# Kernel optimization log

Hardware: AMD Instinct MI355X
Metric: run time of the kernel (lower is better)

## Reference

```python
import math, functools
import jax, jax.numpy as jnp
from jax import lax

D_MODEL = 2048
BATCH = 4
SEQ = 2048
DEPTH = 1
DEC_BATCH = 32
DEC_SEQ = 1
PAST_LEN = 8192

HEAD_DIM = 64
C_MIX = D_MODEL
N_ATT_HEADS = C_MIX // (2 * HEAD_DIM)
N_RW_HEADS = C_MIX // (2 * HEAD_DIM)
C_ATT = N_ATT_HEADS * HEAD_DIM
C_RW = N_RW_HEADS * HEAD_DIM
DIL_WINDOWS = (128, 512, 2048)
DIL_RATES = (1, 4, 16)
MAX_WINDOW = max(DIL_WINDOWS)
Q_BLOCK = 128
ATT_SCALE = HEAD_DIM ** -0.5
W_LORA = 64
A_LORA = 64
G_LORA = 160
C_SHIFT = 3 * C_RW + W_LORA + A_LORA + G_LORA
C_IN = 3 * C_ATT + C_SHIFT
D_FF = 256 * ((8 * D_MODEL // 3 + 255) // 256)
CONV_W = 3
NORM_EPS = 1e-6
LNX_EPS = HEAD_DIM * 1e-5


def rms_norm(x, g, eps=NORM_EPS):
    xf = x.astype(jnp.float32)
    y = xf * lax.rsqrt(jnp.mean(xf * xf, axis=-1, keepdims=True) + eps)
    return (y * g.astype(jnp.float32)).astype(x.dtype)


def _softmax_av(s, vals, spec):
    m = jnp.max(s, axis=-1, keepdims=True)
    e = jnp.exp(s - m)
    den = jnp.sum(e, axis=-1, keepdims=True)
    o = jnp.einsum(spec, e / den, vals.astype(jnp.float32))
    return o, (m + jnp.log(den))[..., 0]


def _mix_branches(outs, lses):
    wts = jax.nn.softmax(jnp.stack(lses, 0), axis=0)
    return jnp.einsum('nbth,nbthe->bthe', wts, jnp.stack(outs, 0))


def _dilated_branch_prompt(q, k, v, rate, n_back):
    B, S, H, E = q.shape
    L = S // rate
    qb = math.gcd(L, Q_BLOCK)
    nblk = L // qb
    qr = q.reshape(B, nblk, qb, rate, H, E)
    pad = ((0, 0), (n_back, 0), (0, 0), (0, 0), (0, 0))
    kp = jnp.pad(k.reshape(B, L, rate, H, E), pad)
    vp = jnp.pad(v.reshape(B, L, rate, H, E), pad)
    idx = jnp.arange(nblk)[:, None] * qb + jnp.arange(qb + n_back)[None, :]
    kb = kp[:, idx]
    vb = vp[:, idx]
    s = jnp.einsum('bnqrhe,bnkrhe->bnrhqk', qr, kb, preferred_element_type=jnp.float32) * ATT_SCALE
    i = jnp.arange(qb)[:, None]
    c = jnp.arange(qb + n_back)[None, :]
    blk = jnp.arange(nblk)[:, None, None]
    mask = (c >= i) & (c <= i + n_back) & (blk * qb + c >= n_back)
    s = jnp.where(mask[None, :, None, None], s, -jnp.inf)
    o, lse = _softmax_av(s, vb, 'bnrhqk,bnkrhe->bnqrhe')
    o = o.reshape(B, S, H, E)
    lse = lse.transpose(0, 1, 4, 2, 3).reshape(B, S, H)
    return o, lse


def dilated_attention_prompt(q, k, v):
    outs, lses = [], []
    for win, rate in zip(DIL_WINDOWS, DIL_RATES):
        o, lse = _dilated_branch_prompt(q, k, v, rate, win // rate)
        outs.append(o)
        lses.append(lse)
    return _mix_branches(outs, lses).astype(q.dtype)


def dilated_attention_sample(q, k, v, k_cache, v_cache):
    T = q.shape[1]
    W = k_cache.shape[1]
    k_all = jnp.concatenate([k_cache.astype(k.dtype), k], axis=1)
    v_all = jnp.concatenate([v_cache.astype(v.dtype), v], axis=1)
    outs, lses = [], []
    for win, rate in zip(DIL_WINDOWS, DIL_RATES):
        n_back = win // rate
        idx = W + jnp.arange(T)[:, None] - rate * jnp.arange(n_back + 1)[None, :]
        valid = idx >= 0
        idx = jnp.maximum(idx, 0)
        kg = k_all[:, idx]
        vg = v_all[:, idx]
        s = jnp.einsum('bthe,btkhe->bhtk', q, kg, preferred_element_type=jnp.float32) * ATT_SCALE
        s = jnp.where(valid[None, None], s, -jnp.inf)
        o, lse = _softmax_av(s, vg, 'bhtk,btkhe->bthe')
        outs.append(o)
        lses.append(lse.transpose(0, 2, 1))
    return _mix_branches(outs, lses).astype(q.dtype)


def rwkv7_group(cols, prev_cols, wkv0, rw_mu, rw_w0, rw_w_up, rw_a0, rw_a_up, rw_g_up,
                rw_k_k, rw_k_a, rw_r_k, rw_lnx_w, rw_lnx_b):
    f32 = jnp.float32
    B, T, _ = cols.shape
    H, E = N_RW_HEADS, HEAD_DIM
    shifted = jnp.concatenate([prev_cols.astype(cols.dtype), cols[:, :-1]], axis=1)
    xs = cols + rw_mu * (shifted - cols)
    r, k, v, wd, ad, gd = jnp.split(
        xs, [C_RW, 2 * C_RW, 3 * C_RW, 3 * C_RW + W_LORA, 3 * C_RW + W_LORA + A_LORA], axis=-1)
    w = -jax.nn.softplus(-(rw_w0 + jnp.tanh(wd) @ rw_w_up).astype(f32)) - 0.5
    decay = jnp.exp(-jnp.exp(w)).reshape(B, T, H, E)
    a = jax.nn.sigmoid((rw_a0 + ad @ rw_a_up).astype(f32)).reshape(B, T, H, E)
    g = jax.nn.sigmoid(gd) @ rw_g_up
    hs = lambda t: t.astype(f32).reshape(B, T, H, E)
    kh, rh, vh = hs(k), hs(r), hs(v)
    kk = kh * rw_k_k.astype(f32).reshape(H, E)
    kk = kk / jnp.maximum(jnp.linalg.norm(kk, axis=-1, keepdims=True), 1e-12)
    k_eff = kh * (1.0 + (a - 1.0) * rw_k_a.astype(f32).reshape(H, E))
    a_vec = -kk
    b_vec = kk * a

    def step(S, inp):
        rt, wt, kt, vt, at, bt = inp
        sa = jnp.einsum('bhij,bhj->bhi', S, at)
        S = S * wt[:, :, None, :] + sa[..., None] * bt[:, :, None, :] + vt[..., None] * kt[:, :, None, :]
        return S, jnp.einsum('bhij,bhj->bhi', S, rt)

    tm = lambda t: jnp.moveaxis(t, 1, 0)
    S_T, ys = lax.scan(step, wkv0.astype(f32), (tm(rh), tm(decay), tm(k_eff), tm(vh), tm(a_vec), tm(b_vec)))
    y = jnp.moveaxis(ys, 0, 1)
    mean = jnp.mean(y, axis=-1, keepdims=True)
    var = jnp.mean(jnp.square(y - mean), axis=-1, keepdims=True)
    yn = (y - mean) * lax.rsqrt(var + LNX_EPS) * rw_lnx_w.astype(f32).reshape(H, E) + rw_lnx_b.astype(f32).reshape(H, E)
    bonus = jnp.sum(rh * k_eff * rw_r_k.astype(f32).reshape(H, E), axis=-1, keepdims=True) * vh
    out = (yn + bonus).reshape(B, T, C_RW).astype(cols.dtype) * g
    return out, cols[:, -1:], S_T


def decoder_layer(x, attend, rw_prev, wkv0, ffn_prev, norm_mix_g, w_in, att_out_g, rw_mu, rw_w0, rw_w_up,
                  rw_a0, rw_a_up, rw_g_up, rw_k_k, rw_k_a, rw_r_k, rw_lnx_w, rw_lnx_b, w_o,
                  norm_ffn_g, ffn_w_up, ffn_conv_w, ffn_conv_b, ffn_w_down):
    B, T, _ = x.shape
    H, E = N_ATT_HEADS, HEAD_DIM
    h = rms_norm(x, norm_mix_g)
    p = h @ w_in
    q = p[..., :C_ATT].reshape(B, T, H, E)
    k = p[..., C_ATT:2 * C_ATT].reshape(B, T, H, E)
    v = p[..., 2 * C_ATT:3 * C_ATT].reshape(B, T, H, E)
    o_att = attend(q, k, v)
    o_att = rms_norm(o_att, att_out_g.reshape(H, E)).reshape(B, T, C_ATT)
    o_rw, rw_last, wkv_T = rwkv7_group(p[..., 3 * C_ATT:], rw_prev, wkv0, rw_mu, rw_w0, rw_w_up, rw_a0,
                                       rw_a_up, rw_g_up, rw_k_k, rw_k_a, rw_r_k, rw_lnx_w, rw_lnx_b)
    x = x + jnp.concatenate([o_att, o_rw], axis=-1) @ w_o
    h2 = rms_norm(x, norm_ffn_g)
    u = h2 @ ffn_w_up
    up = jnp.concatenate([ffn_prev.astype(u.dtype), u], axis=1)
    c = ffn_conv_b + sum(ffn_conv_w[j] * up[:, j:j + T] for j in range(CONV_W))
    gate, val = jnp.split(c, 2, axis=-1)
    x = x + (jax.nn.silu(gate) * val) @ ffn_w_down
    return x, k, v, rw_last, wkv_T, up[:, -(CONV_W - 1):]


def setup_inputs(seed: int = 0) -> dict:
    key = jax.random.key(seed)
    ks = jax.random.split(key, 28)
    win_buf = min(MAX_WINDOW, PAST_LEN)
    nrm = lambda kk, shape, scale=1.0: scale * jax.random.normal(kk, shape, jnp.float32)
    L = DEPTH
    return {
        "x_prompt": nrm(ks[0], (BATCH, SEQ, D_MODEL)),
        "x_sample": nrm(ks[1], (DEC_BATCH, DEC_SEQ, D_MODEL)),
        "cache_att_k": nrm(ks[2], (L, DEC_BATCH, win_buf, N_ATT_HEADS, HEAD_DIM)),
        "cache_att_v": nrm(ks[3], (L, DEC_BATCH, win_buf, N_ATT_HEADS, HEAD_DIM)),
        "state_rwkv_shift": nrm(ks[4], (L, DEC_BATCH, 1, C_SHIFT)),
        "state_rwkv_wkv": nrm(ks[5], (L, DEC_BATCH, N_RW_HEADS, HEAD_DIM, HEAD_DIM), 0.3),
        "state_ffn_conv": nrm(ks[6], (L, DEC_BATCH, CONV_W - 1, 2 * D_FF)),
        "norm_mix_g": 1.0 + nrm(ks[7], (L, D_MODEL), 0.02),
        "w_in": nrm(ks[8], (L, D_MODEL, C_IN), D_MODEL ** -0.5),
        "att_out_g": 1.0 + nrm(ks[9], (L, C_ATT), 0.02),
        "rw_mu": jax.random.uniform(ks[10], (L, C_SHIFT), jnp.float32),
        "rw_w0": jax.random.uniform(ks[11], (L, C_RW), jnp.float32, minval=-5.0, maxval=0.0),
        "rw_w_up": nrm(ks[12], (L, W_LORA, C_RW), 0.5 * W_LORA ** -0.5),
        "rw_a0": nrm(ks[13], (L, C_RW), 0.5),
        "rw_a_up": nrm(ks[14], (L, A_LORA, C_RW), A_LORA ** -0.5),
        "rw_g_up": nrm(ks[15], (L, G_LORA, C_RW), G_LORA ** -0.5),
        "rw_k_k": 0.85 + nrm(ks[16], (L, C_RW), 0.05),
        "rw_k_a": 1.0 + nrm(ks[17], (L, C_RW), 0.05),
        "rw_r_k": nrm(ks[18], (L, C_RW), 0.1),
        "rw_lnx_w": 1.0 + nrm(ks[19], (L, C_RW), 0.02),
        "rw_lnx_b": nrm(ks[20], (L, C_RW), 0.02),
        "w_o": nrm(ks[21], (L, C_MIX, D_MODEL), C_MIX ** -0.5),
        "norm_ffn_g": 1.0 + nrm(ks[22], (L, D_MODEL), 0.02),
        "ffn_w_up": nrm(ks[23], (L, D_MODEL, 2 * D_FF), D_MODEL ** -0.5),
        "ffn_conv_w": nrm(ks[24], (L, CONV_W, 2 * D_FF), CONV_W ** -0.5),
        "ffn_conv_b": nrm(ks[25], (L, 2 * D_FF), 0.02),
        "ffn_w_down": nrm(ks[26], (L, D_FF, D_MODEL), D_FF ** -0.5),
        "norm_final_g": 1.0 + nrm(ks[27], (D_MODEL,), 0.02),
    }


def reference(x_prompt, x_sample, cache_att_k, cache_att_v, state_rwkv_shift, state_rwkv_wkv, state_ffn_conv,
              norm_mix_g, w_in, att_out_g, rw_mu, rw_w0, rw_w_up, rw_a0, rw_a_up, rw_g_up, rw_k_k, rw_k_a,
              rw_r_k, rw_lnx_w, rw_lnx_b, w_o, norm_ffn_g, ffn_w_up, ffn_conv_w, ffn_conv_b, ffn_w_down,
              norm_final_g):
    B, S, _ = x_prompt.shape
    win_p = min(MAX_WINDOW, S)
    rw_prev_p = jnp.zeros((B, 1, C_SHIFT), x_prompt.dtype)
    wkv_p0 = jnp.zeros((B, N_RW_HEADS, HEAD_DIM, HEAD_DIM), jnp.float32)
    ffn_prev_p = jnp.zeros((B, CONV_W - 1, 2 * D_FF), x_prompt.dtype)
    xp, xs = x_prompt, x_sample
    pk, pv, prw, pwkv, pffn = [], [], [], [], []
    sk, sv, srw, swkv, sffn = [], [], [], [], []
    for l in range(DEPTH):
        lp = dict(norm_mix_g=norm_mix_g[l], w_in=w_in[l], att_out_g=att_out_g[l], rw_mu=rw_mu[l],
                  rw_w0=rw_w0[l], rw_w_up=rw_w_up[l], rw_a0=rw_a0[l], rw_a_up=rw_a_up[l], rw_g_up=rw_g_up[l],
                  rw_k_k=rw_k_k[l], rw_k_a=rw_k_a[l], rw_r_k=rw_r_k[l], rw_lnx_w=rw_lnx_w[l],
                  rw_lnx_b=rw_lnx_b[l], w_o=w_o[l], norm_ffn_g=norm_ffn_g[l], ffn_w_up=ffn_w_up[l],
                  ffn_conv_w=ffn_conv_w[l], ffn_conv_b=ffn_conv_b[l], ffn_w_down=ffn_w_down[l])
        xp, kp_, vp_, rwp, wkvp, ffp = decoder_layer(xp, dilated_attention_prompt, rw_prev_p, wkv_p0,
# ... rest of the reference not shown
```

## Files before the change

### kernel.hip

```cpp
#include <hip/hip_runtime.h>
#include <hip/hip_cooperative_groups.h>
#include <cstdio>
#include <cstdint>
#include <cstring>
namespace cg = cooperative_groups;

#define DI __device__ __forceinline__
#define LAS __attribute__((address_space(3)))
typedef unsigned short bf16_t;
typedef short bf16x8 __attribute__((ext_vector_type(8)));
typedef float f32x4 __attribute__((ext_vector_type(4)));
typedef float f32x16 __attribute__((ext_vector_type(16)));
typedef unsigned u32x4 __attribute__((ext_vector_type(4)));
typedef unsigned u32x2 __attribute__((ext_vector_type(2)));

constexpr int D = 2048, MP = 8192, MS = 32, MT = 8224, MPAD = 8448, SEQ = 2048;
constexpr int CIN = 6432, NIN = 6656, CSH = 3360, FF2 = 11264, FF = 5632;
constexpr int NLO = 3072, KLO = 384;
constexpr int NS = 16, SEGL = 128, TB = 8;
constexpr int NTHREADS = 512, NWAVES = 8;
constexpr int LDS_BYTES = 131072 + 16384;

constexpr size_t O_YP = 0;
constexpr size_t O_YS = O_YP + (size_t)MP * D;
// ... 217 lines not shown
                        { u32x2 w; w.x = cvt_pk(v[0], v[1]); w.y = cvt_pk(v[2], v[3]); *(u32x2*)(RW + (size_t)row * CSH + c) = w; }
                        if (row >= MP) *(f32x4*)(out + O_SRW + (size_t)(row - MP) * CSH + c) = v;
                        else if ((row & (SEQ - 1)) == SEQ - 1) *(f32x4*)(out + O_PRW + (size_t)(row >> 11) * CSH + c) = v;
                    }
                }
            }
        EPI_LOOP_END
    }
};
struct EpiBf {
    bf16_t* C; int ldc;
    DI void operator()(const AccT& acc, const pg8::Unit& u, int wr, int wc, int fr, int fq) const {
        const int row0 = u.pm * 256 + wr * 64 + fr, col0 = u.pn * 256 + wc * 32 + 4 * fq;
#pragma unroll
        for (int ai = 0; ai < 2; ++ai)
#pragma unroll
            for (int m = 0; m < 4; ++m) { const int row = row0 + ai * 128 + m * 16;
#pragma unroll
                for (int bj = 0; bj < 2; ++bj)
#pragma unroll
                    for (int n = 0; n < 2; ++n) { const int col = col0 + bj * 128 + n * 16; const f32x4 v = acc[ai][bj][m][n];
                        u32x2 w; w.x = cvt_pk(v[0], v[1]); w.y = cvt_pk(v[2], v[3]);
                        *(u32x2*)(C + (size_t)row * ldc + col) = w; }
                asm volatile("" ::: "memory");
            }
    }
};
struct EpiWo {
    const float *xp; const float* gf; float* X1; bf16_t* H; float* RSS;
    DI void operator()(const AccT& acc, const pg8::Unit& u, int wr, int wc, int fr, int fq) const {
        const int row0 = u.pm * 256 + wr * 64 + fr, col0 = u.pn * 256 + wc * 32 + 4 * fq;
#pragma unroll
        for (int ai = 0; ai < 2; ++ai)
#pragma unroll
            for (int m = 0; m < 4; ++m) {
                const int row = row0 + ai * 128 + m * 16; float ss = 0.f;
#pragma unroll
                for (int bj = 0; bj < 2; ++bj)
#pragma unroll
                    for (int n = 0; n < 2; ++n) {
                        const int col = col0 + bj * 128 + n * 16;
                        const f32x4 x1 = *(const f32x4*)(xp + (size_t)row * D + col) + acc[ai][bj][m][n];
                        *(f32x4*)(X1 + (size_t)row * D + col) = x1;
                        const f32x4 gg = *(const f32x4*)(gf + col);
                        u32x2 w; w.x = cvt_pk(x1[0] * gg[0], x1[1] * gg[1]); w.y = cvt_pk(x1[2] * gg[2], x1[3] * gg[3]);
                        *(u32x2*)(H + (size_t)row * D + col) = w;
                        ss += (x1[0] * x1[0] + x1[1] * x1[1]) + (x1[2] * x1[2] + x1[3] * x1[3]);
                    }
                ss += __shfl_xor(ss, 16); ss += __shfl_xor(ss, 32);
                if (fq == 0) atomic_add_f32(RSS + row, ss);
            }
    }
};
struct EpiUp {
    bf16_t* U; float* out; const float* RSS;
    DI void operator()(const AccT& acc, const pg8::Unit& u, int wr, int wc, int fr, int fq) const {
        float rs[2][4];
        { const int row0_ = u.pm * 256 + wr * 64 + fr;
#pragma unroll
          for (int ai = 0; ai < 2; ++ai)
#pragma unroll
              for (int m = 0; m < 4; ++m) rs[ai][m] = rsqrtf(RSS[row0_ + ai * 128 + m * 16] * (1.f / D) + 1e-6f); }
        EPI_LOOP_BEGIN_S
            if (row < MT) {
                u32x2 w; w.x = cvt_pk(v[0], v[1]); w.y = cvt_pk(v[2], v[3]);
                *(u32x2*)(U + (size_t)row * FF2 + col) = w;
                if (row >= MP) *(f32x4*)(out + O_SFFN + (size_t)(row - MP) * 2 * FF2 + FF2 + col) = v;
                else if ((row & (SEQ - 1)) >= SEQ - 2) *(f32x4*)(out + O_PFFN + ((size_t)(row >> 11) * 2 + ((row & (SEQ - 1)) - (SEQ - 2))) * FF2 + col) = v;
            }
        EPI_LOOP_END
    }
};
#ifndef MK_P11_SCALE
#define MK_P11_SCALE 1.0f
#endif
struct EpiDn {
    float* X1;
    DI void operator()(const AccT& acc, const pg8::Unit& u, int wr, int wc, int fr, int fq) const {
        EPI_LOOP_BEGIN
            if (row < MT) { float* p = X1 + (size_t)row * D + col; *(f32x4*)p = *(const f32x4*)p + v * MK_P11_SCALE; }
        EPI_LOOP_END
    }
};

DI void transpose_item(const float* W, int K, int N, bf16_t* WT, int ldt, float* scr, int item, int lane) {
    const int nblk = N / 32, kb = item / nblk, nb = item % nblk, k0 = 64 * kb, n0 = 32 * nb;
#pragma unroll 8
    for (int i = 0; i < 32; ++i) { const int kk = 2 * i + (lane >> 5); scr[kk * 33 + (lane & 31)] = W[(size_t)(k0 + kk) * N + n0 + (lane & 31)]; }
    __builtin_amdgcn_fence(__ATOMIC_RELEASE, "wavefront"); asm volatile("s_waitcnt lgkmcnt(0)" ::: "memory");
    const int c = lane & 7;
#pragma unroll
    for (int j = 0; j < 4; ++j) { const int n = (lane >> 3) + 8 * j; const float* s = scr + (8 * c) * 33 + n;
        u32x4 o; o.x = pk2(s[0 * 33], s[1 * 33]); o.y = pk2(s[2 * 33], s[3 * 33]); o.z = pk2(s[4 * 33], s[5 * 33]); o.w = pk2(s[6 * 33], s[7 * 33]);
        *(u32x4*)(WT + (size_t)(n0 + n) * ldt + k0 + 8 * c) = o; }
    asm volatile("s_waitcnt lgkmcnt(0)" ::: "memory");
}
DI void rms_row_bf16(const float* xrow, const float* g, bf16_t* orow, int lane) {
    const f32x4* xr = (const f32x4*)xrow + lane; const f32x4* gr = (const f32x4*)g + lane;
    f32x4 v[8]; float s = 0.f;
#pragma unroll
    for (int j = 0; j < 8; ++j) { v[j] = xr[64 * j]; s += (v[j].x * v[j].x + v[j].y * v[j].y) + (v[j].z * v[j].z + v[j].w * v[j].w); }
    const float rstd = rsqrtf(wave_sum(s) * (1.f / D) + 1e-6f);
    u32x2* o8 = (u32x2*)orow + lane;
#pragma unroll
    for (int j = 0; j < 8; ++j) { const f32x4 gg = gr[64 * j]; u32x2 w; w.x = pk2(v[j].x * rstd * gg.x, v[j].y * rstd * gg.y); w.y = pk2(v[j].z * rstd * gg.z, v[j].w * rstd * gg.w); o8[64 * j] = w; }
}
DI void rms_row_f32(const float* xrow, const float* g, float* orow, int lane) {
    const f32x4* xr = (const f32x4*)xrow + lane; const f32x4* gr = (const f32x4*)g + lane;
    f32x4 v[8]; float s = 0.f;
#pragma unroll
    for (int j = 0; j < 8; ++j) { v[j] = xr[64 * j]; s += (v[j].x * v[j].x + v[j].y * v[j].y) + (v[j].z * v[j].z + v[j].w * v[j].w); }
    const float rstd = rsqrtf(wave_sum(s) * (1.f / D) + 1e-6f);
    f32x4* o = (f32x4*)orow + lane;
#pragma unroll
    for (int j = 0; j < 8; ++j) { const f32x4 gg = gr[64 * j]; o[64 * j] = v[j] * rstd * gg; }
}
DI void zero_row_bf16(bf16_t* orow, int ncols, int lane) {
    for (int c = lane * 8; c < ncols; c += 512) *(u32x4*)(orow + c) = (u32x4){0u, 0u, 0u, 0u};
}

DI void phase_prologue(const Args& a, unsigned char* lds, int gw, int ngw, int lane, int wave) {
    unsigned char* ws = a.ws;
    float* scr = (float*)(lds + wave * 16384);
    bf16_t* Win = (bf16_t*)(ws + WS_WIN); bf16_t* Wlo = (bf16_t*)(ws + WS_WLO);
    constexpr int IT_IN = (D / 64) * (CIN / 32);
    for (int it = gw; it < IT_IN; it += ngw) transpose_item(a.in[I_WIN], D, CIN, Win, D, scr, it, lane);
    for (int r = CIN + gw; r < NIN; r += ngw) zero_row_bf16(Win + (size_t)r * D, D, lane);
    {
        const int gt = gw * 64 + lane, ngt = ngw * 64;
        for (int i = gt; i < NLO * KLO; i += ngt) {
            const int n = i / KLO, k = i % KLO; float v = 0.f;
            if (n < 1024) { if (k < 64) v = a.in[I_WUP][k * 1024 + n]; }
            else if (n < 2048) { if (k >= 64 && k < 128) v = a.in[I_AUP][(k - 64) * 1024 + (n - 1024)]; }
            else { if (k >= 128 && k < 288) v = a.in[I_GUP][(k - 128) * 1024 + (n - 2048)]; }
            Wlo[i] = (bf16_t)bf_rne(v);
        }
    }
    { float* RSS = (float*)(ws + WS_RSS); for (int i = gw * 64 + lane; i < MPAD; i += ngw * 64) RSS[i] = 0.f; }
    bf16_t* H = (bf16_t*)(ws + WS_H);
    for (int m = gw; m < MPAD; m += ngw) {
        if (m < MT) rms_row_bf16(m < MP ? a.in[I_XP] + (size_t)m * D : a.in[I_XS] + (size_t)(m - MP) * D, a.in[I_NMG], H + (size_t)m * D, lane);
        else zero_row_bf16(H + (size_t)m * D, D, lane);
    }
}


DI void convert_wo_wup(const Args& a, unsigned char* lds, int wi, int nw, int wave, int lane) {
    float* scr = (float*)(lds + wave * 16384);
    constexpr int IT_O = (D / 64) * (D / 32), IT_UP = (D / 64) * (FF2 / 32);
    for (int it = wi; it < IT_O + IT_UP; it += nw) {
        if (it < IT_O) transpose_item(a.in[I_WO], D, D, (bf16_t*)(a.ws + WS_WO), D, scr, it, lane);
        else transpose_item(a.in[I_FUP], D, FF2, (bf16_t*)(a.ws + WS_WUP), D, scr, it - IT_O, lane);
    }
}
DI void convert_wdn(const Args& a, unsigned char* lds, int wi, int nw, int wave, int lane) {
    float* scr = (float*)(lds + wave * 16384);
    constexpr int IT_DN = (FF / 64) * (D / 32);
    for (int it = wi; it < IT_DN; it += nw) transpose_item(a.in[I_FDN], FF, D, (bf16_t*)(a.ws + WS_WDN), FF, scr, it, lane);
}

DI float rw_prev_val(const Args& a, const bf16_t* RW, int m, int j) {
    if (m < MP) return (m & (SEQ - 1)) == 0 ? 0.f : bf2f(RW[(size_t)(m - 1) * CSH + j]);
    return a.in[I_SSH][(size_t)(m - MP) * CSH + j];
}
DI void lora_input_row(const Args& a, int m, int lane) {
    bf16_t* ALO = (bf16_t*)(a.ws + WS_ALO) + (size_t)m * KLO;
    if (m >= MT) { for (int c = lane; c < KLO; c += 64) ALO[c] = 0; return; }
    const bf16_t* RW = (const bf16_t*)(a.ws + WS_RW);
    const bf16_t* cur = RW + (size_t)m * CSH;
    for (int c = lane; c < KLO; c += 64) {
        float v = 0.f;
        if (c < 288) {
            const int j = 3072 + c; const float x = bf2f(cur[j]), p = rw_prev_val(a, RW, m, j); const float xs = x + a.in[I_MU][j] * (p - x);
            v = c < 64 ? 1.f - 2.f * __builtin_amdgcn_rcpf(1.f + __expf(2.f * xs)) : (c < 128 ? xs : __builtin_amdgcn_rcpf(1.f + __expf(-xs)));
        }
        ALO[c] = (bf16_t)bf_rne(v);
    }
}

DI int crow(int reg, int h) { return (reg & 3) + 8 * (reg >> 2) + 4 * h; }
typedef short s16x4 __attribute__((ext_vector_type(4)));
constexpr int VPITCH = 192;
DI void attn_prompt_unit(const Args& a, unsigned char* lds, int unit, int wave, int lane) {
    const bf16_t* Qb = (const bf16_t*)(a.ws + WS_QB); const bf16_t* Kb = (const bf16_t*)(a.ws + WS_KB); const bf16_t* Vb = (const bf16_t*)(a.ws + WS_VB);
    bf16_t* PO = (bf16_t*)(a.ws + WS_PART); float* PML = (float*)(a.ws + WS_PML);
    LAS unsigned char* img = (LAS unsigned char*)lds + wave * (32 * VPITCH);
    const int blk = unit & 63, br = (unit >> 6) % 3, bh = unit / 192, b = bh >> 4, h = bh & 15;
    const int rate = br == 0 ? 1 : (br == 1 ? 4 : 16), L = SEQ / rate, bpc = L / 32;
    const int rho = blk / bpc, l0 = (blk % bpc) * 32;
    const int r = lane & 31, hh = lane >> 5;
    const int mq = b * SEQ + rho + rate * (l0 + r);
    bf16x8 qf[4];
#pragma unroll
    for (int ks = 0; ks < 4; ++ks) qf[ks] = *(const bf16x8*)(Qb + ((size_t)bh * SEQ + rho + rate * (l0 + r)) * 64 + ks * 16 + 8 * hh);
    f32x16 o0, o1;
#pragma unroll
    for (int i = 0; i < 16; ++i) { o0[i] = 0.f; o1[i] = 0.f; }
    float mrun = -1e30f, lrun = 0.f;
    const int lq = l0 + r;
    const int c0 = l0 >= 128 ? 0 : (128 - l0) >> 5;
    const bf16_t* kbase = Kb + ((size_t)bh * SEQ + rho) * 64 + 8 * hh;
    const bf16_t* vbase = Vb + ((size_t)bh * SEQ + rho) * 64 + 8 * (lane & 7);
    bf16x8 kreg[4]; u32x4 vreg[4];
#define AT_PREFETCH(ch_) do { const int lk0_ = l0 - 128 + 32 * (ch_); \
        _Pragma("unroll") for (int ks = 0; ks < 4; ++ks) kreg[ks] = *(const bf16x8*)(kbase + (size_t)(rate * (lk0_ + r)) * 64 + ks * 16); \
// ... 331 lines not shown
    const int m = b * SEQ + seg * SEGL + sub * 32 + r;
    f32x16 acc0, acc1;
#pragma unroll
    for (int i = 0; i < 16; ++i) { acc0[i] = 0.f; acc1[i] = 0.f; }
    const bf16_t* qrow = QS + (size_t)m * 1024 + h * 64 + 8 * hh;
    const float* s0 = SST + (size_t)pair * 4096 + (size_t)r * 64 + 8 * hh; const float* s1 = s0 + 32 * 64;
#pragma unroll
    for (int ks = 0; ks < 4; ++ks) {
        const bf16x8 qf = *(const bf16x8*)(qrow + ks * 16);
        const bf16x8 a0 = cvt8(*(const f32x4*)(s0 + ks * 16), *(const f32x4*)(s0 + ks * 16 + 4));
        const bf16x8 a1 = cvt8(*(const f32x4*)(s1 + ks * 16), *(const f32x4*)(s1 + ks * 16 + 4));
        acc0 = __builtin_amdgcn_mfma_f32_32x32x16_bf16(a0, qf, acc0, 0, 0, 0);
        acc1 = __builtin_amdgcn_mfma_f32_32x32x16_bf16(a1, qf, acc1, 0, 0, 0);
    }
    const bf16_t* yl = YL + (size_t)m * 1024 + h * 64 + 4 * hh;
    float y[32]; float sum = 0.f;
#pragma unroll
    for (int rt = 0; rt < 2; ++rt)
#pragma unroll
        for (int g = 0; g < 4; ++g) { const u32x2 yw = *(const u32x2*)(yl + rt * 32 + 8 * g); const f32x4 v = {__uint_as_float(yw.x << 16), __uint_as_float(yw.x & 0xffff0000u), __uint_as_float(yw.y << 16), __uint_as_float(yw.y & 0xffff0000u)};
#pragma unroll
            for (int e = 0; e < 4; ++e) { const float yy = v[e] + (rt == 0 ? acc0[4 * g + e] : acc1[4 * g + e]); y[rt * 16 + 4 * g + e] = yy; sum += yy; } }
    sum += __shfl_xor(sum, 32);
    const float mean = sum * (1.f / 64.f);
    float vs = 0.f;
#pragma unroll
    for (int e = 0; e < 32; ++e) { y[e] -= mean; vs += y[e] * y[e]; }
    vs += __shfl_xor(vs, 32);
    const float rstd = rsqrtf(vs * (1.f / 64.f) + 64e-5f);
    const bf16_t* gb = GB + ((size_t)m * 16 + h) * 128 + 4 * hh;
    const float* lw = a.in[I_LNW] + h * 64 + 4 * hh; const float* lb = a.in[I_LNB] + h * 64 + 4 * hh;
    bf16_t* orow = O + (size_t)m * D + 1024 + h * 64 + 4 * hh;
#pragma unroll
    for (int rt = 0; rt < 2; ++rt)
#pragma unroll
        for (int g = 0; g < 4; ++g) {
            const int off = rt * 32 + 8 * g;
            const f32x4 w4 = *(const f32x4*)(lw + off), b4 = *(const f32x4*)(lb + off);
            const u32x2 gw = *(const u32x2*)(gb + off), bw = *(const u32x2*)(gb + 64 + off);
            const float gg[4] = {__uint_as_float(gw.x << 16), __uint_as_float(gw.x & 0xffff0000u), __uint_as_float(gw.y << 16), __uint_as_float(gw.y & 0xffff0000u)};
            const float bb[4] = {__uint_as_float(bw.x << 16), __uint_as_float(bw.x & 0xffff0000u), __uint_as_float(bw.y << 16), __uint_as_float(bw.y & 0xffff0000u)};
            float o[4];
#pragma unroll
            for (int e = 0; e < 4; ++e) o[e] = (y[rt * 16 + 4 * g + e] * rstd * w4[e] + b4[e] + bb[e]) * gg[e];
            u32x2 w; w.x = pk2(o[0], o[1]); w.y = pk2(o[2], o[3]);
            *(u32x2*)(orow + off) = w;
        }
}

DI void unpack8(const u32x4 w, float (&u)[8]) {
    u[0] = __uint_as_float(w.x << 16); u[1] = __uint_as_float(w.x & 0xffff0000u); u[2] = __uint_as_float(w.y << 16); u[3] = __uint_as_float(w.y & 0xffff0000u);
    u[4] = __uint_as_float(w.z << 16); u[5] = __uint_as_float(w.z & 0xffff0000u); u[6] = __uint_as_float(w.w << 16); u[7] = __uint_as_float(w.w & 0xffff0000u);
}
constexpr int CONV_NCH = (256 * NTHREADS) / (FF / 8);
DI void conv_sweep(const Args& a, int idx) {
    const int fg = idx % (FF / 8), cls = idx / (FF / 8), f = fg * 8;
    if (cls >= CONV_NCH) return;
    const bf16_t* U = (const bf16_t*)(a.ws + WS_U); bf16_t* ACT = (bf16_t*)(a.ws + WS_ACT);
    const float* cw = a.in[I_FCW]; const float* cb = a.in[I_FCB];
    float w0[2][8], w1[2][8], w2[2][8], bb[2][8];
#pragma unroll
    for (int p = 0; p < 2; ++p)
#pragma unroll
        for (int j = 0; j < 8; ++j) { const int col = p * FF + f + j; w0[p][j] = cw[col]; w1[p][j] = cw[FF2 + col]; w2[p][j] = cw[2 * FF2 + col]; bb[p][j] = cb[col]; }
    for (int mb = cls; mb < MT; mb += 3 * CONV_NCH) {
        u32x4 x0[3][2], x1[3][2], x2[3][2];
#pragma unroll
        for (int q = 0; q < 3; ++q) {
            const int m = mb + q * CONV_NCH < MT ? mb + q * CONV_NCH : mb; const bool pr = m < MP; const int t = m & (SEQ - 1);
#pragma unroll
            for (int p = 0; p < 2; ++p) {
                const bf16_t* up = U + (size_t)m * FF2 + p * FF + f;
                x0[q][p] = *(const u32x4*)up; x1[q][p] = (u32x4){0u, 0u, 0u, 0u}; x2[q][p] = (u32x4){0u, 0u, 0u, 0u};
                if (pr && t >= 1) x1[q][p] = *(const u32x4*)(up - FF2);
                if (pr && t >= 2) x2[q][p] = *(const u32x4*)(up - 2 * FF2);
            }
        }
#pragma unroll
        for (int q = 0; q < 3; ++q) {
            const int m = mb + q * CONV_NCH;
            if (m < MT) {
                const bool pr = m < MP;
                float u0[2][8], u1[2][8], u2[2][8];
#pragma unroll
                for (int p = 0; p < 2; ++p) { unpack8(x0[q][p], u0[p]); unpack8(x1[q][p], u1[p]); unpack8(x2[q][p], u2[p]); }
                if (!pr) {
#pragma unroll
                    for (int p = 0; p < 2; ++p) {
                        const float* st = a.in[I_SFFN] + (size_t)(m - MP) * 2 * FF2 + p * FF + f;
                        float* so = a.out + O_SFFN + (size_t)(m - MP) * 2 * FF2 + p * FF + f;
#pragma unroll
                        for (int j = 0; j < 8; ++j) { u2[p][j] = st[j]; u1[p][j] = st[FF2 + j]; so[j] = u1[p][j]; }
                    }
                }
                float o[8];
#pragma unroll
                for (int j = 0; j < 8; ++j) {
                    const float gt = bb[0][j] + w0[0][j] * u2[0][j] + w1[0][j] * u1[0][j] + w2[0][j] * u0[0][j];
                    const float vl = bb[1][j] + w0[1][j] * u2[1][j] + w1[1][j] * u1[1][j] + w2[1][j] * u0[1][j];
                    o[j] = gt * __builtin_amdgcn_rcpf(1.f + __expf(-gt)) * vl;
                }
                u32x4 w; w.x = pk2(o[0], o[1]); w.y = pk2(o[2], o[3]); w.z = pk2(o[4], o[5]); w.w = pk2(o[6], o[7]);
                *(u32x4*)(ACT + (size_t)m * FF + f) = w;
            }
        }
    }
}

#define XB_TMO      128
#define XB_XCNT(j)  (256  + 64 * (j))
#define XB_XSUB(j)  (1280 + 64 * (j))
#define XB_XGEN(j)  (2304 + 64 * (j))
#define XB_TOP      3328
#define XB_TOPGEN   3392
#define XCD_BAR_WORDS 3456
#define XB_SPIN_CAP (1u << 18)
DI unsigned xb_ld(unsigned* p)              { return __hip_atomic_load(p, __ATOMIC_RELAXED, __HIP_MEMORY_SCOPE_AGENT); }
DI unsigned xb_add(unsigned* p, unsigned v) { return __hip_atomic_fetch_add(p, v, __ATOMIC_RELAXED, __HIP_MEMORY_SCOPE_AGENT); }
DI unsigned xb_xcc_id() { return (unsigned)__builtin_amdgcn_s_getreg((3 << 11) | 20) & 0xFu; }
#define XB_SPIN(cond, bar) do { unsigned _sp = 0; while (cond) { __builtin_amdgcn_s_sleep(1); \
    if ((++_sp & 255u) == 0u) { if (xb_ld(&(bar)[XB_TMO])) break; if (_sp > XB_SPIN_CAP) { atomicAdd(&(bar)[XB_TMO], 1u); break; } } } } while (0)
struct XcdBarrier { unsigned* bar; unsigned x; volatile LAS unsigned* st; };
DI XcdBarrier xcd_barrier_post(unsigned* bar, volatile LAS unsigned* st) {
    XcdBarrier b; b.bar = bar; b.x = xb_xcc_id(); b.st = st;
    if (threadIdx.x == 0) (void)xb_add(&bar[XB_XCNT(b.x)], 1u);
    return b;
}
DI void xcd_barrier_complete(unsigned* bar, unsigned x, unsigned& nloc, unsigned& nx) {
    const unsigned G = gridDim.x * gridDim.y * gridDim.z;
    unsigned sum, cnt, mine, sp = 0u;
    for (;;) {
        sum = 0u; cnt = 0u; mine = 0u;
#pragma unroll
        for (unsigned j = 0; j < 16; ++j) { const unsigned c = xb_ld(&bar[XB_XCNT(j)]); sum += c; cnt += (c > 0u) ? 1u : 0u; mine = (j == x) ? c : mine; }
        if (sum == G) break;
        __builtin_amdgcn_s_sleep(1);
        if ((++sp & 255u) == 0u) { if (xb_ld(&bar[XB_TMO])) break; if (sp > XB_SPIN_CAP) { atomicAdd(&bar[XB_TMO], 1u); break; } }
    }
    nloc = mine > 0u ? mine : 1u; nx = cnt > 0u ? cnt : 1u;
}
DI void xcd_barrier(const XcdBarrier& b) {
    asm volatile("s_waitcnt vmcnt(0)" ::: "memory");
    __syncthreads();
    if (threadIdx.x == 0) {
        unsigned* bar = b.bar;
        __builtin_amdgcn_s_waitcnt(0);
        unsigned nloc = b.st[0], nx = b.st[1];
        if (nloc == 0u) { xcd_barrier_complete(bar, b.x, nloc, nx); b.st[0] = nloc; b.st[1] = nx; }
        const unsigned old = xb_add(&bar[XB_XSUB(b.x)], 1u);
        const unsigned gen = old / nloc;
        if (old + 1u == (gen + 1u) * nloc) {
            __builtin_amdgcn_fence(__ATOMIC_RELEASE, "agent");
            asm volatile("s_waitcnt vmcnt(0)" ::: "memory");
            const unsigned og = xb_add(&bar[XB_TOP], 1u);
            const unsigned tg = og / nx;
            if (og + 1u == (tg + 1u) * nx) xb_add(&bar[XB_TOPGEN], 1u);
            else XB_SPIN(xb_ld(&bar[XB_TOPGEN]) == tg, bar);
            __builtin_amdgcn_fence(__ATOMIC_ACQUIRE, "agent");
            xb_add(&bar[XB_XGEN(b.x)], 1u);
// ... 67 lines not shown
        pg8::Gemm g{(const bf16_t*)(ws + WS_H), (const bf16_t*)(ws + WS_WIN), MPAD, NIN, D}; pg8::StaticOrder S; S.init(MPAD, NIN, G, bid);
        EpiIn E{(bf16_t*)(ws + WS_QB), (bf16_t*)(ws + WS_KB), (bf16_t*)(ws + WS_VB), (bf16_t*)(ws + WS_RW), a.out};
        pg8::gemm_phase<EpiIn>(ldsl, g, S, E);
        {
            const int nu = (MPAD / 256) * (NIN / 256), rem = nu % G, first = rem == 0 ? 0 : rem, nfree = G - first;
            if (bid >= first) convert_wo_wup(a, lds, (bid - first) * NWAVES + wave, nfree * NWAVES, wave, lane);
        }
    }
    SEAM(1);
    if (IN(2)) {
        for (int u = bid; u < 256; u += G) attn_sample_wg(a, lds, u, wave, lane);
        for (int u = gw; u < 64 * 3 * 64; u += ngw) attn_prompt_unit(a, lds, u, wave, lane);
        for (int m = gw; m < MPAD; m += ngw) lora_input_row(a, m, lane);
    }
    SEAM(2);
    if (IN(3)) {
        pg8::Gemm g{(const bf16_t*)(ws + WS_ALO), (const bf16_t*)(ws + WS_WLO), MPAD, NLO, KLO}; pg8::StaticOrder S; S.init(MPAD, NLO, G, bid);
        EpiBf E{(bf16_t*)(ws + WS_L), NLO};
        pg8::gemm_phase<EpiBf>(ldsl, g, S, E);
#pragma unroll 2
        for (int t = gw; t < MP * 4; t += ngw) attn_merge_task(a, t, lane);
    }
    SEAM(3);
    if (IN(4)) {
#ifndef NO_P1
        for (int u = bid; u < 64 * NS / 4; u += G) scan_pass1_unit(a, lds, u, wave, lane);
#endif

    }
    SEAM(4);
    if (IN(5)) {
        if (G >= 128) {
            if (bid < 64) scan_pass2_unit(a, lds, bid, wave, lane);
            else for (int u = (bid - 64) * NWAVES + wave; u < 512; u += (G - 64) * NWAVES) scan_sample_unit(a, lds, u, wave, lane);
        } else {
            for (int ch = bid; ch < 64; ch += G) scan_pass2_unit(a, lds, ch, wave, lane);
            for (int u = gw; u < 512; u += ngw) scan_sample_unit(a, lds, u, wave, lane);
        }
    }
    SEAM(5);
    if (IN(6)) { for (int u = gw; u < 64 * NS * 4; u += ngw) scan_pass3_unit(a, u, lane); }
    SEAM(6);
    if (IN(7)) {
        pg8::Gemm g{(const bf16_t*)(ws + WS_O), (const bf16_t*)(ws + WS_WO), MP, D, D}; pg8::StaticOrder S; S.init(MP, D, G, bid);
        EpiWo E{a.in[I_XP], a.in[I_NFG], (float*)(ws + WS_X1), (bf16_t*)(ws + WS_H), (float*)(ws + WS_RSS)};
        pg8::gemm_phase<EpiWo>(ldsl, g, S, E);
        for (int u = bid; u < D / 32; u += G)
            skinny_unit((const bf16_t*)(ws + WS_O) + (size_t)MP * D, D, (const bf16_t*)(ws + WS_WO), D, u, a.in[I_XS], D, (float*)(ws + WS_X1) + (size_t)MP * D, D, lds, wave, lane,
                        a.in[I_NFG], (bf16_t*)(ws + WS_H) + (size_t)MP * D, (float*)(ws + WS_RSS) + MP);
    }
    SEAM(7);
    if (IN(9)) {
        pg8::Gemm g{(const bf16_t*)(ws + WS_H), (const bf16_t*)(ws + WS_WUP), MPAD, FF2, D}; pg8::StaticOrder S; S.init(MPAD, FF2, G, bid);
        EpiUp E{(bf16_t*)(ws + WS_U), a.out, (const float*)(ws + WS_RSS)};
        pg8::gemm_phase<EpiUp>(ldsl, g, S, E);
        {
            const int nu = (MPAD / 256) * (FF2 / 256), rem = nu % G, first = rem == 0 ? 0 : rem, nfree = G - first;
            if (bid >= first) convert_wdn(a, lds, (bid - first) * NWAVES + wave, nfree * NWAVES, wave, lane);
        }
    }
    SEAM(9);
    if (IN(10)) { if (G == 256) conv_sweep(a, bid * NTHREADS + tid); else for (int it = bid * NTHREADS + tid; it < CONV_NCH * (FF / 8); it += G * NTHREADS) conv_sweep(a, it); }
    SEAM(10);
    if (IN(11)) {
        pg8::Gemm g{(const bf16_t*)(ws + WS_ACT), (const bf16_t*)(ws + WS_WDN), MP, D, FF}; pg8::StaticOrder S; S.init(MP, D, G, bid);
        EpiDn E{(float*)(ws + WS_X1)};
        pg8::gemm_phase<EpiDn>(ldsl, g, S, E);
        for (int u = bid; u < D / 32; u += G)
            skinny_unit((const bf16_t*)(ws + WS_ACT) + (size_t)MP * FF, FF, (const bf16_t*)(ws + WS_WDN), FF, u, (const float*)(ws + WS_X1) + (size_t)MP * D, D, (float*)(ws + WS_X1) + (size_t)MP * D, D, lds, wave, lane);
    }
    SEAM(11);
    if (IN(12)) {
        for (int m = gw; m < MT; m += ngw)
            rms_row_f32((const float*)(ws + WS_X1) + (size_t)m * D, a.in[I_NFIN], m < MP ? a.out + O_YP + (size_t)m * D : a.out + O_YS + (size_t)(m - MP) * D, lane);
    }
#undef IN
#undef SEAM
}

#ifndef MK_ONE_LAUNCH
#define MK_ONE_LAUNCH 1
#endif
#ifndef MK_DBL_MASK
#define MK_DBL_MASK 0x0
#endif

extern "C" void kernel_launch(void* const* d_in, const int* in_sizes, int n_in, void* d_out, int out_size, void* d_ws, size_t ws_size, hipStream_t stream) {
    static int grid = 0;
    if (!grid) {
        if (n_in != 28 || (size_t)out_size != O_END || ws_size < WS_END) fprintf(stderr, "kernel_launch: unexpected shapes: n_in %d out %d (want %zu) ws %zu (want %zu)\n", n_in, out_size, O_END, ws_size, WS_END);
        int dev = 0, cus = 0; hipGetDevice(&dev); hipDeviceGetAttribute(&cus, hipDeviceAttributeMultiprocessorCount, dev);
        hipFuncSetAttribute((const void*)mk_fwd<true>, hipFuncAttributeMaxDynamicSharedMemorySize, LDS_BYTES);
        hipFuncSetAttribute((const void*)mk_fwd<false>, hipFuncAttributeMaxDynamicSharedMemorySize, LDS_BYTES);
        int per_cu = 0; hipOccupancyMaxActiveBlocksPerMultiprocessor(&per_cu, mk_fwd<true>, NTHREADS, LDS_BYTES);
        if (per_cu < 1) { fprintf(stderr, "kernel_launch: occupancy query says %d blocks/CU\n", per_cu); per_cu = 1; }
        grid = cus > 0 ? cus : 256;
    }
    Args a; memset(&a, 0, sizeof(a));
    for (int i = 0; i < 28; ++i) a.in[i] = (const float*)d_in[i];
    a.out = (float*)d_out; a.ws = (unsigned char*)d_ws;
#if MK_ONE_LAUNCH
    if (hipMemsetAsync((char*)d_ws + WS_BAR, 0, BAR_BYTES, stream) != hipSuccess) { fprintf(stderr, "kernel_launch: memset of the barrier words failed\n"); return; }
    a.ph_lo = 0; a.ph_hi = NPH;
    void* args[] = {&a};
    hipError_t e = hipLaunchCooperativeKernel((const void*)mk_fwd<true>, dim3(grid), dim3(NTHREADS), args, LDS_BYTES, stream);
    if (e != hipSuccess) fprintf(stderr, "cooperative launch failed: %s (grid %d)\n", hipGetErrorString(e), grid);
#else
    for (int p = 0; p < 13; ++p) {
        a.ph_lo = p; a.ph_hi = p + 1;
        mk_fwd<false><<<dim3(grid), dim3(NTHREADS), LDS_BYTES, stream>>>(a);
        if ((MK_DBL_MASK >> p) & 1) mk_fwd<false><<<dim3(grid), dim3(NTHREADS), LDS_BYTES, stream>>>(a);
    }
#endif
}
```

Before: 1.461 ms.

## Fuse causal conv and SwiGLU into up-projection GEMM epilogue

```diff
diff --git a/kernel.hip b/kernel.hip
--- a/kernel.hip
+++ b/kernel.hip
@@ -293,24 +293,77 @@
             }
     }
 };
-struct EpiUp {
-    bf16_t* U; float* out; const float* RSS;
+#define DPP_MOV(v, ctrl) __int_as_float(__builtin_amdgcn_update_dpp(0, __float_as_int(v), (ctrl), 0xf, 0xf, false))
+struct EpiUpF {
+    bf16_t* ACT; float* out; const float* RSS; const float* cw; const float* cb; float* EDGE; LAS float* xch;
     DI void operator()(const AccT& acc, const pg8::Unit& u, int wr, int wc, int fr, int fq) const {
-        float rs[2][4];
-        { const int row0_ = u.pm * 256 + wr * 64 + fr;
-#pragma unroll
-          for (int ai = 0; ai < 2; ++ai)
-#pragma unroll
-              for (int m = 0; m < 4; ++m) rs[ai][m] = rsqrtf(RSS[row0_ + ai * 128 + m * 16] * (1.f / D) + 1e-6f); }
-        EPI_LOOP_BEGIN_S
-            if (row < MT) {
-                u32x2 w; w.x = cvt_pk(v[0], v[1]); w.y = cvt_pk(v[2], v[3]);
-                *(u32x2*)(U + (size_t)row * FF2 + col) = w;
-                if (row >= MP) *(f32x4*)(out + O_SFFN + (size_t)(row - MP) * 2 * FF2 + FF2 + col) = v;
-                else if ((row & (SEQ - 1)) >= SEQ - 2) *(f32x4*)(out + O_PFFN + ((size_t)(row >> 11) * 2 + ((row & (SEQ - 1)) - (SEQ - 2))) * FF2 + col) = v;
+        const int wave = wr * 4 + wc, row0 = u.pm * 256 + wr * 64 + fr, f0 = u.pn * 128 + wc * 32 + 4 * fq;
+#define UPF_RS(ai_, m_) rsqrtf(RSS[row0 + (ai_) * 128 + (m_) * 16] * (1.f / D) + 1e-6f)
+        if (fr >= 14) {
+#pragma unroll
+            for (int ai = 0; ai < 2; ++ai)
+#pragma unroll
+                for (int bj = 0; bj < 2; ++bj)
+#pragma unroll
+                    for (int n = 0; n < 2; ++n)
+                        *(LAS f32x4*)(xch + wave * 256 + ((((ai * 2 + (fr - 14)) * 2 + bj) * 2 + n) * 4 + fq) * 4) = acc[ai][bj][3][n] * UPF_RS(ai, 3);
+        }
+        asm volatile("s_waitcnt lgkmcnt(0)" ::: "memory"); __builtin_amdgcn_s_barrier(); asm volatile("" ::: "memory");
+        __builtin_amdgcn_s_barrier(); asm volatile("" ::: "memory");
+        const bool prompt = u.pm < MP / 256;
+#pragma unroll
+        for (int n = 0; n < 2; ++n) {
+            const int f = f0 + 16 * n;
+            asm volatile("" ::: "memory");
+            const f32x4 w0g = *(const f32x4*)(cw + f), w1g = *(const f32x4*)(cw + FF2 + f), w2g = *(const f32x4*)(cw + 2 * FF2 + f), bg = *(const f32x4*)(cb + f);
+#pragma unroll
+            for (int ai = 0; ai < 2; ++ai) {
+                const bool have = (wr == 1) || (ai == 1);
+                const int nbw = wr == 1 ? wave - 4 : wave + 4, nai = wr == 1 ? ai : 0;
+                f32x4 pg = {0.f, 0.f, 0.f, 0.f}, pv = {0.f, 0.f, 0.f, 0.f};
+                if (have && fr >= 14) {
+                    pg = *(const LAS f32x4*)(xch + nbw * 256 + ((((nai * 2 + (fr - 14)) * 2 + 0) * 2 + n) * 4 + fq) * 4);
+                    pv = *(const LAS f32x4*)(xch + nbw * 256 + ((((nai * 2 + (fr - 14)) * 2 + 1) * 2 + n) * 4 + fq) * 4);
+                }
+#pragma unroll
+                for (int m = 0; m < 4; ++m) {
+                    const int row = row0 + ai * 128 + m * 16;
+                    const float rsm = UPF_RS(ai, m);
+                    const f32x4 g = acc[ai][0][m][n] * rsm, v = acc[ai][1][m][n] * rsm;
+                    float o[4];
+#pragma unroll
+                    for (int e = 0; e < 4; ++e) {
+                        const float ga1 = DPP_MOV(g[e], 0x121), gb1 = DPP_MOV(pg[e], 0x121), ga2 = DPP_MOV(g[e], 0x122), gb2 = DPP_MOV(pg[e], 0x122);
+                        const float g1 = fr >= 1 ? ga1 : gb1, g2 = fr >= 2 ? ga2 : gb2;
+                        const float cg = bg[e] + w0g[e] * g2 + w1g[e] * g1 + w2g[e] * g[e];
+                        o[e] = cg * __builtin_amdgcn_rcpf(1.f + __expf(-cg));
+                    }
+                    {
+                        const f32x4 w0v = *(const f32x4*)(cw + FF + f), w1v = *(const f32x4*)(cw + FF2 + FF + f), w2v = *(const f32x4*)(cw + 2 * FF2 + FF + f), bv = *(const f32x4*)(cb + FF + f);
+#pragma unroll
+                        for (int e = 0; e < 4; ++e) {
+                            const float va1 = DPP_MOV(v[e], 0x121), vb1 = DPP_MOV(pv[e], 0x121), va2 = DPP_MOV(v[e], 0x122), vb2 = DPP_MOV(pv[e], 0x122);
+                            const float v1 = fr >= 1 ? va1 : vb1, v2 = fr >= 2 ? va2 : vb2;
+                            o[e] *= bv[e] + w0v[e] * v2 + w1v[e] * v1 + w2v[e] * v[e];
+                        }
+                        asm volatile("" ::: "memory");
+                    }
+                    const int tr = wr * 64 + ai * 128 + m * 16 + fr;
+                    if (prompt) {
+                        u32x2 w; w.x = cvt_pk(o[0], o[1]); w.y = cvt_pk(o[2], o[3]);
+                        *(u32x2*)((char*)ACT + ((unsigned)row * (unsigned)FF + (unsigned)f) * 2u) = w;
+                    }
+                    if (prompt ? (tr < 2 || tr >= 254) : tr < MS) {
+                        const int er = prompt ? u.pm * 4 + (tr < 2 ? tr : tr - 252) : 128 + tr;
+                        float* ed = (float*)((char*)EDGE + ((unsigned)er * (unsigned)FF2 + (unsigned)f) * 4u);
+                        *(f32x4*)ed = g; *(f32x4*)(ed + FF) = v;
+                    }
+                    pg = g; pv = v;
+                }
             }
-        EPI_LOOP_END
-    }
+        }
+    }
+#undef UPF_RS
 };
 #ifndef MK_P11_SCALE
 #define MK_P11_SCALE 1.0f
@@ -324,8 +377,10 @@
     }
 };
 
+template <bool UPPERM = false>
 DI void transpose_item(const float* W, int K, int N, bf16_t* WT, int ldt, float* scr, int item, int lane) {
     const int nblk = N / 32, kb = item / nblk, nb = item % nblk, k0 = 64 * kb, n0 = 32 * nb;
+    const int d0 = UPPERM ? (((n0 < FF ? n0 : n0 - FF) >> 7) * 256 + (n0 < FF ? 0 : 128) + ((n0 < FF ? n0 : n0 - FF) & 127)) : n0;
 #pragma unroll 8
     for (int i = 0; i < 32; ++i) { const int kk = 2 * i + (lane >> 5); scr[kk * 33 + (lane & 31)] = W[(size_t)(k0 + kk) * N + n0 + (lane & 31)]; }
     __builtin_amdgcn_fence(__ATOMIC_RELEASE, "wavefront"); asm volatile("s_waitcnt lgkmcnt(0)" ::: "memory");
@@ -333,7 +388,7 @@
 #pragma unroll
     for (int j = 0; j < 4; ++j) { const int n = (lane >> 3) + 8 * j; const float* s = scr + (8 * c) * 33 + n;
         u32x4 o; o.x = pk2(s[0 * 33], s[1 * 33]); o.y = pk2(s[2 * 33], s[3 * 33]); o.z = pk2(s[4 * 33], s[5 * 33]); o.w = pk2(s[6 * 33], s[7 * 33]);
-        *(u32x4*)(WT + (size_t)(n0 + n) * ldt + k0 + 8 * c) = o; }
+        *(u32x4*)(WT + (size_t)(d0 + n) * ldt + k0 + 8 * c) = o; }
     asm volatile("s_waitcnt lgkmcnt(0)" ::: "memory");
 }
 DI void rms_row_bf16(const float* xrow, const float* g, bf16_t* orow, int lane) {
@@ -391,7 +446,7 @@
     constexpr int IT_O = (D / 64) * (D / 32), IT_UP = (D / 64) * (FF2 / 32);
     for (int it = wi; it < IT_O + IT_UP; it += nw) {
         if (it < IT_O) transpose_item(a.in[I_WO], D, D, (bf16_t*)(a.ws + WS_WO), D, scr, it, lane);
-        else transpose_item(a.in[I_FUP], D, FF2, (bf16_t*)(a.ws + WS_WUP), D, scr, it - IT_O, lane);
+        else transpose_item<true>(a.in[I_FUP], D, FF2, (bf16_t*)(a.ws + WS_WUP), D, scr, it - IT_O, lane);
     }
 }
 DI void convert_wdn(const Args& a, unsigned char* lds, int wi, int nw, int wave, int lane) {
@@ -829,59 +884,47 @@
     u[0] = __uint_as_float(w.x << 16); u[1] = __uint_as_float(w.x & 0xffff0000u); u[2] = __uint_as_float(w.y << 16); u[3] = __uint_as_float(w.y & 0xffff0000u);
     u[4] = __uint_as_float(w.z << 16); u[5] = __uint_as_float(w.z & 0xffff0000u); u[6] = __uint_as_float(w.w << 16); u[7] = __uint_as_float(w.w & 0xffff0000u);
 }
-constexpr int CONV_NCH = (256 * NTHREADS) / (FF / 8);
-DI void conv_sweep(const Args& a, int idx) {
-    const int fg = idx % (FF / 8), cls = idx / (FF / 8), f = fg * 8;
-    if (cls >= CONV_NCH) return;
-    const bf16_t* U = (const bf16_t*)(a.ws + WS_U); bf16_t* ACT = (bf16_t*)(a.ws + WS_ACT);
+constexpr int FIX_ROWS = 28 * 2 + MS + 8;
+DI void conv_fix(const Args& a, int idx) {
+    const int fg = idx % (FF / 8), ri = idx / (FF / 8), f = fg * 8;
+    if (ri >= FIX_ROWS) return;
+    const float* EDGE = (const float*)(a.ws + WS_U); bf16_t* ACT = (bf16_t*)(a.ws + WS_ACT);
     const float* cw = a.in[I_FCW]; const float* cb = a.in[I_FCB];
-    float w0[2][8], w1[2][8], w2[2][8], bb[2][8];
+    const float *p0, *p1, *p2; int m;
+    if (ri < 56) {
+        const int ti = ri >> 1, k = ri & 1, pm = ti + 1 + ti / 7;
+        m = pm * 256 + k;
+        p0 = EDGE + ((size_t)pm * 4 + k) * FF2;
+        p1 = k == 0 ? EDGE + ((size_t)(pm - 1) * 4 + 3) * FF2 : EDGE + ((size_t)pm * 4 + 0) * FF2;
+        p2 = k == 0 ? EDGE + ((size_t)(pm - 1) * 4 + 2) * FF2 : EDGE + ((size_t)(pm - 1) * 4 + 3) * FF2;
+    } else if (ri >= 56 + MS) {
+        const int q = ri - 56 - MS, bb = q >> 1, k = q & 1;
+        const float* src = EDGE + ((size_t)(bb * 8 + 7) * 4 + 2 + k) * FF2; float* dst = a.out + O_PFFN + ((size_t)bb * 2 + k) * FF2;
+#pragma unroll
+        for (int p = 0; p < 2; ++p) { *(f32x4*)(dst + p * FF + f) = *(const f32x4*)(src + p * FF + f); *(f32x4*)(dst + p * FF + f + 4) = *(const f32x4*)(src + p * FF + f + 4); }
+        return;
+    } else {
+        const int b = ri - 56; m = MP + b;
+        p0 = EDGE + (size_t)(128 + b) * FF2;
+        { float* s1 = a.out + O_SFFN + (size_t)b * 2 * FF2 + FF2;
+#pragma unroll
+          for (int p = 0; p < 2; ++p) { *(f32x4*)(s1 + p * FF + f) = *(const f32x4*)(p0 + p * FF + f); *(f32x4*)(s1 + p * FF + f + 4) = *(const f32x4*)(p0 + p * FF + f + 4); } }
+        p1 = a.in[I_SFFN] + (size_t)b * 2 * FF2 + FF2;
+        p2 = a.in[I_SFFN] + (size_t)b * 2 * FF2;
+        float* so = a.out + O_SFFN + (size_t)b * 2 * FF2;
+#pragma unroll
+        for (int p = 0; p < 2; ++p) { *(f32x4*)(so + p * FF + f) = *(const f32x4*)(p1 + p * FF + f); *(f32x4*)(so + p * FF + f + 4) = *(const f32x4*)(p1 + p * FF + f + 4); }
+    }
+    float c[2][8];
 #pragma unroll
     for (int p = 0; p < 2; ++p)
 #pragma unroll
-        for (int j = 0; j < 8; ++j) { const int col = p * FF + f + j; w0[p][j] = cw[col]; w1[p][j] = cw[FF2 + col]; w2[p][j] = cw[2 * FF2 + col]; bb[p][j] = cb[col]; }
-    for (int mb = cls; mb < MT; mb += 3 * CONV_NCH) {
-        u32x4 x0[3][2], x1[3][2], x2[3][2];
-#pragma unroll
-        for (int q = 0; q < 3; ++q) {
-            const int m = mb + q * CONV_NCH < MT ? mb + q * CONV_NCH : mb; const bool pr = m < MP; const int t = m & (SEQ - 1);
-#pragma unroll
-            for (int p = 0; p < 2; ++p) {
-                const bf16_t* up = U + (size_t)m * FF2 + p * FF + f;
-                x0[q][p] = *(const u32x4*)up; x1[q][p] = (u32x4){0u, 0u, 0u, 0u}; x2[q][p] = (u32x4){0u, 0u, 0u, 0u};
-                if (pr && t >= 1) x1[q][p] = *(const u32x4*)(up - FF2);
-                if (pr && t >= 2) x2[q][p] = *(const u32x4*)(up - 2 * FF2);
-            }
-        }
-#pragma unroll
-        for (int q = 0; q < 3; ++q) {
-            const int m = mb + q * CONV_NCH;
-            if (m < MT) {
-                const bool pr = m < MP;
-                float u0[2][8], u1[2][8], u2[2][8];
-#pragma unroll
-                for (int p = 0; p < 2; ++p) { unpack8(x0[q][p], u0[p]); unpack8(x1[q][p], u1[p]); unpack8(x2[q][p], u2[p]); }
-                if (!pr) {
-#pragma unroll
-                    for (int p = 0; p < 2; ++p) {
-                        const float* st = a.in[I_SFFN] + (size_t)(m - MP) * 2 * FF2 + p * FF + f;
-                        float* so = a.out + O_SFFN + (size_t)(m - MP) * 2 * FF2 + p * FF + f;
-#pragma unroll
-                        for (int j = 0; j < 8; ++j) { u2[p][j] = st[j]; u1[p][j] = st[FF2 + j]; so[j] = u1[p][j]; }
-                    }
-                }
-                float o[8];
-#pragma unroll
-                for (int j = 0; j < 8; ++j) {
-                    const float gt = bb[0][j] + w0[0][j] * u2[0][j] + w1[0][j] * u1[0][j] + w2[0][j] * u0[0][j];
-                    const float vl = bb[1][j] + w0[1][j] * u2[1][j] + w1[1][j] * u1[1][j] + w2[1][j] * u0[1][j];
-                    o[j] = gt * __builtin_amdgcn_rcpf(1.f + __expf(-gt)) * vl;
-                }
-                u32x4 w; w.x = pk2(o[0], o[1]); w.y = pk2(o[2], o[3]); w.z = pk2(o[4], o[5]); w.w = pk2(o[6], o[7]);
-                *(u32x4*)(ACT + (size_t)m * FF + f) = w;
-            }
-        }
-    }
+        for (int j = 0; j < 8; ++j) { const int col = p * FF + f + j; c[p][j] = cb[col] + cw[col] * p2[col] + cw[FF2 + col] * p1[col] + cw[2 * FF2 + col] * p0[col]; }
+    float o[8];
+#pragma unroll
+    for (int j = 0; j < 8; ++j) o[j] = c[0][j] * __builtin_amdgcn_rcpf(1.f + __expf(-c[0][j])) * c[1][j];
+    u32x4 w; w.x = pk2(o[0], o[1]); w.y = pk2(o[2], o[3]); w.z = pk2(o[4], o[5]); w.w = pk2(o[6], o[7]);
+    *(u32x4*)(ACT + (size_t)m * FF + f) = w;
 }
 
 #define XB_TMO      128
@@ -1055,15 +1098,15 @@
     SEAM(7);
     if (IN(9)) {
         pg8::Gemm g{(const bf16_t*)(ws + WS_H), (const bf16_t*)(ws + WS_WUP), MPAD, FF2, D}; pg8::StaticOrder S; S.init(MPAD, FF2, G, bid);
-        EpiUp E{(bf16_t*)(ws + WS_U), a.out, (const float*)(ws + WS_RSS)};
-        pg8::gemm_phase<EpiUp>(ldsl, g, S, E);
+        EpiUpF E{(bf16_t*)(ws + WS_ACT), a.out, (const float*)(ws + WS_RSS), a.in[I_FCW], a.in[I_FCB], (float*)(ws + WS_U), (LAS float*)(ldsl + 131072)};
+        pg8::gemm_phase<EpiUpF>(ldsl, g, S, E);
         {
             const int nu = (MPAD / 256) * (FF2 / 256), rem = nu % G, first = rem == 0 ? 0 : rem, nfree = G - first;
             if (bid >= first) convert_wdn(a, lds, (bid - first) * NWAVES + wave, nfree * NWAVES, wave, lane);
         }
     }
     SEAM(9);
-    if (IN(10)) { if (G == 256) conv_sweep(a, bid * NTHREADS + tid); else for (int it = bid * NTHREADS + tid; it < CONV_NCH * (FF / 8); it += G * NTHREADS) conv_sweep(a, it); }
+    if (IN(10)) { for (int it = bid * NTHREADS + tid; it < FIX_ROWS * (FF / 8); it += G * NTHREADS) conv_fix(a, it); }
     SEAM(10);
     if (IN(11)) {
         pg8::Gemm g{(const bf16_t*)(ws + WS_ACT), (const bf16_t*)(ws + WS_WDN), MP, D, FF}; pg8::StaticOrder S; S.init(MP, D, G, bid);
```

Result: faster. 1.420 ms (-2.9%).
